# Kernel optimization log

Measured on AMD Instinct MI355X. Metric: run time of the kernel, lower is better.

The kernel has to match this reference:

```python
"""Hybrid decoder layer with parallel head groups (Hymba-style integration).

One layer = pre-RMSNorm -> ONE combined input projection whose columns are split
between two token mixers that read the same normalised input:
  * Conformer convolution group (512 channels): GLU -> causal depthwise conv (width 31)
    -> LayerNorm over channels -> swish (the final pointwise projection is the conv
    group's row block of the shared output projection)
  * Native-sparse-attention group (8 query heads x 64, 2 KV groups): compressed-block,
    selected-block top-k (gathered) and sliding-window branches, each with its own K/V,
    combined per head by sigmoid gates; ALiBi distance penalties in every branch.
Group outputs are concatenated -> ONE output projection -> residual add;
then pre-RMSNorm squared-ReLU MLP -> residual add; final RMSNorm.

Input  x: (BATCH, SEQ, D_MODEL) float32
Output  : (BATCH, SEQ, D_MODEL)
"""
import jax, jax.numpy as jnp
from jax import lax

D_MODEL = 1024
BATCH = 8
SEQ = 4096
DEPTH = 1

D_CONV = 512
CONV_WIDTH = 31
N_HEADS = 8
HEAD_DIM = 64
N_KV = 2
HPG = N_HEADS // N_KV
D_ATTN = N_HEADS * HEAD_DIM
D_KV = N_KV * HEAD_DIM
N_BRANCH = 3
D_IN = 2 * D_CONV + D_ATTN + 2 * N_BRANCH * D_KV + N_BRANCH * N_HEADS
CMP_BLOCK = 32
CMP_STRIDE = 16
CMP_HIDDEN = 256
SEL_BLOCK = 64
SEL_TOP = 16
WINDOW = 512
Q_CHUNK = 64
D_FF = 4 * D_MODEL
EPS = 1e-6
NEG = -1e30
FORCE = 1e30


def rmsnorm(x, g):
    xf = x.astype(jnp.float32)
    y = xf * lax.rsqrt(jnp.mean(xf * xf, axis=-1, keepdims=True) + EPS)
    return (y * g.astype(jnp.float32)).astype(x.dtype)


def layernorm(x, g, b):
    xf = x.astype(jnp.float32)
    mu = jnp.mean(xf, axis=-1, keepdims=True)
    var = jnp.mean(jnp.square(xf - mu), axis=-1, keepdims=True)
    y = (xf - mu) * lax.rsqrt(var + EPS)
    return (y * g.astype(jnp.float32) + b.astype(jnp.float32)).astype(x.dtype)


def alibi_slopes(n):
    return jnp.exp2(-8.0 * jnp.arange(1, n + 1, dtype=jnp.float32) / n)


def conformer_conv(u_val, u_gate, dw_w, dw_b, ln_g, ln_b):
    u = u_val * jax.nn.sigmoid(u_gate)
    y = lax.conv_general_dilated(
        u, dw_w.astype(u.dtype), window_strides=(1,), padding=[(CONV_WIDTH - 1, 0)],
        dimension_numbers=("NWC", "WIO", "NWC"), feature_group_count=D_CONV) + dw_b
    y = layernorm(y, ln_g, ln_b)
    return jax.nn.silu(y)


def compress(kv, pe, w1, w2):
    B, G, T, dh = kv.shape
    ch = kv.reshape(B, G, T // CMP_STRIDE, CMP_STRIDE, dh)
    blocks = jnp.concatenate([ch[:, :, :-1], ch[:, :, 1:]], axis=3) + pe
    flat = blocks.reshape(B, G, blocks.shape[2], CMP_BLOCK * dh)
    return jax.nn.gelu(flat @ w1) @ w2


def nsa_attention(q, k_cmp, v_cmp, k_sel, v_sel, k_win, v_win, gates,
                  ck_pe, ck_w1, ck_w2, cv_pe, cv_w1, cv_w2):
    B, G, _, T, dh = q.shape
    n_chunks = T // Q_CHUNK
    n_sel = T // SEL_BLOCK
    n_top = min(SEL_TOP, n_sel)
    kc = compress(k_cmp, ck_pe, ck_w1, ck_w2)
    vc = compress(v_cmp, cv_pe, cv_w1, cv_w2)
    n_cmp = kc.shape[2]
    c_idx = jnp.arange(n_cmp)
    cmp_pos = c_idx * CMP_STRIDE + (CMP_BLOCK - 1)
    j_idx = jnp.arange(n_sel)
    overlap = ((c_idx[:, None] * CMP_STRIDE < (j_idx[None, :] + 1) * SEL_BLOCK)
               & (c_idx[:, None] * CMP_STRIDE + CMP_BLOCK > j_idx[None, :] * SEL_BLOCK)
               ).astype(jnp.float32)
    kb = k_sel.reshape(B, G, n_sel, SEL_BLOCK, dh)
    vb = v_sel.reshape(B, G, n_sel, SEL_BLOCK, dh)
    kw = jnp.pad(k_win, ((0, 0), (0, 0), (WINDOW, 0), (0, 0)))
    vw = jnp.pad(v_win, ((0, 0), (0, 0), (WINDOW, 0), (0, 0)))
    slopes = alibi_slopes(N_HEADS).reshape(1, G, HPG, 1, 1)
    scale = HEAD_DIM ** -0.5
    bi = jnp.arange(B)[:, None, None, None]
    gi = jnp.arange(G)[None, :, None, None]

    def chunk(ci):
        q0 = ci * Q_CHUNK
        qc = lax.dynamic_slice_in_dim(q, q0, Q_CHUNK, axis=3) * scale
        gc = lax.dynamic_slice_in_dim(gates, q0, Q_CHUNK, axis=3)
        t = q0 + jnp.arange(Q_CHUNK)

        s = jnp.einsum("bghqd,bgcd->bghqc", qc, kc).astype(jnp.float32)
        dist = (t[:, None] - cmp_pos[None, :]).astype(jnp.float32)
        valid = dist >= 0
        s = jnp.where(valid, s - slopes * dist, NEG)
        p_cmp = jnp.where(valid, jax.nn.softmax(s, axis=-1), 0.0)
        o_cmp = jnp.einsum("bghqc,bgcd->bghqd", p_cmp, vc.astype(jnp.float32))

        imp = jnp.einsum("bghqc,cj->bgqj", p_cmp, overlap)
        jt = t // SEL_BLOCK
        future = j_idx[None, :] > jt[:, None]
        forced = ((j_idx[None, :] == 0) | (j_idx[None, :] == jt[:, None])
                  | (j_idx[None, :] == jt[:, None] - 1))
        imp = jnp.where(forced, FORCE, jnp.where(future, NEG, imp))
        _, idx = lax.top_k(imp, n_top)
        ks = kb[bi, gi, idx]
        vs = vb[bi, gi, idx]
        s_pos = idx[..., None] * SEL_BLOCK + jnp.arange(SEL_BLOCK)
        d = (t[None, None, :, None, None] - s_pos)[:, :, None].astype(jnp.float32)
        s = jnp.einsum("bghqd,bgqnkd->bghqnk", qc, ks).astype(jnp.float32)
        s = jnp.where(d >= 0, s - slopes[..., None] * d, NEG)
        s = s.reshape(B, G, HPG, Q_CHUNK, n_top * SEL_BLOCK)
        p_sel = jax.nn.softmax(s, axis=-1)
        o_sel = jnp.einsum("bghqm,bgqmd->bghqd", p_sel,
                           vs.reshape(B, G, Q_CHUNK, n_top * SEL_BLOCK, dh).astype(jnp.float32))

        kwc = lax.dynamic_slice_in_dim(kw, q0, WINDOW + Q_CHUNK, axis=2)
        vwc = lax.dynamic_slice_in_dim(vw, q0, WINDOW + Q_CHUNK, axis=2)
        w_pos = q0 - WINDOW + jnp.arange(WINDOW + Q_CHUNK)
        dw = (t[:, None] - w_pos[None, :]).astype(jnp.float32)
        valid_w = (dw >= 0) & (dw < WINDOW) & (w_pos >= 0)[None, :]
        s = jnp.einsum("bghqd,bgkd->bghqk", qc, kwc).astype(jnp.float32)
        s = jnp.where(valid_w, s - slopes * dw, NEG)
        p_win = jax.nn.softmax(s, axis=-1)
        o_win = jnp.einsum("bghqk,bgkd->bghqd", p_win, vwc.astype(jnp.float32))

        gf = gc.astype(jnp.float32)
        o = gf[..., 0:1] * o_cmp + gf[..., 1:2] * o_sel + gf[..., 2:3] * o_win
        return o.astype(q.dtype)

    outs = lax.map(chunk, jnp.arange(n_chunks))
    return outs.transpose(1, 0, 4, 2, 3, 5).reshape(B, T, N_HEADS * HEAD_DIM)


def hybrid_layer(x, norm1_g, w_in, dw_w, dw_b, cln_g, cln_b, ck_pe, ck_w1, ck_w2,
                 cv_pe, cv_w1, cv_w2, w_out, norm2_g, w_ff1, w_ff2):
    B, T, _ = x.shape
    h = rmsnorm(x, norm1_g)
    z = h @ w_in
    o1 = D_CONV
    o2 = 2 * D_CONV
    o3 = o2 + D_ATTN
    o4 = o3 + 2 * N_BRANCH * D_KV
    u_val, u_gate, q, kv, g = z[..., :o1], z[..., o1:o2], z[..., o2:o3], z[..., o3:o4], z[..., o4:]
    kv = kv.reshape(B, T, 2 * N_BRANCH, N_KV, HEAD_DIM).transpose(2, 0, 3, 1, 4)
    q = q.reshape(B, T, N_KV, HPG, HEAD_DIM).transpose(0, 2, 3, 1, 4)
    g = jax.nn.sigmoid(g).reshape(B, T, N_KV, HPG, N_BRANCH).transpose(0, 2, 3, 1, 4)
    conv_out = conformer_conv(u_val, u_gate, dw_w, dw_b, cln_g, cln_b)
    attn_out = nsa_attention(q, kv[0], kv[1], kv[2], kv[3], kv[4], kv[5], g,
                             ck_pe, ck_w1, ck_w2, cv_pe, cv_w1, cv_w2)
    x = x + jnp.concatenate([conv_out, attn_out], axis=-1) @ w_out
    h = rmsnorm(x, norm2_g)
    x = x + jnp.square(jax.nn.relu(h @ w_ff1)) @ w_ff2
    return x


def setup_inputs(seed: int = 0) -> dict:
    key = jax.random.key(seed)
    ks = jax.random.split(key, 20)
    L = DEPTH
    nrm = lambda k, shape, s: jax.random.normal(k, shape, jnp.float32) * s
    return {
        "x": jax.random.normal(ks[0], (BATCH, SEQ, D_MODEL), jnp.float32),
        "norm1_g": 1.0 + nrm(ks[1], (L, D_MODEL), 0.01),
        "w_in": nrm(ks[2], (L, D_MODEL, D_IN), D_MODEL ** -0.5),
        "dw_w": nrm(ks[3], (L, CONV_WIDTH, 1, D_CONV), CONV_WIDTH ** -0.5),
        "dw_b": nrm(ks[4], (L, D_CONV), 0.01),
        "cln_g": 1.0 + nrm(ks[5], (L, D_CONV), 0.01),
        "cln_b": nrm(ks[6], (L, D_CONV), 0.01),
        "ck_pe": nrm(ks[7], (L, CMP_BLOCK, HEAD_DIM), 0.1),
        "ck_w1": nrm(ks[8], (L, CMP_BLOCK * HEAD_DIM, CMP_HIDDEN), (CMP_BLOCK * HEAD_DIM) ** -0.5),
        "ck_w2": nrm(ks[9], (L, CMP_HIDDEN, HEAD_DIM), CMP_HIDDEN ** -0.5),
        "cv_pe": nrm(ks[10], (L, CMP_BLOCK, HEAD_DIM), 0.1),
        "cv_w1": nrm(ks[11], (L, CMP_BLOCK * HEAD_DIM, CMP_HIDDEN), (CMP_BLOCK * HEAD_DIM) ** -0.5),
        "cv_w2": nrm(ks[12], (L, CMP_HIDDEN, HEAD_DIM), CMP_HIDDEN ** -0.5),
        "w_out": nrm(ks[13], (L, D_CONV + D_ATTN, D_MODEL), (D_CONV + D_ATTN) ** -0.5),
        "norm2_g": 1.0 + nrm(ks[14], (L, D_MODEL), 0.01),
        "w_ff1": nrm(ks[15], (L, D_MODEL, D_FF), D_MODEL ** -0.5),
        "w_ff2": nrm(ks[16], (L, D_FF, D_MODEL), D_FF ** -0.5),
        "norm_f_g": 1.0 + nrm(ks[17], (D_MODEL,), 0.01),
    }


def reference(x, norm1_g, w_in, dw_w, dw_b, cln_g, cln_b, ck_pe, ck_w1, ck_w2,
              cv_pe, cv_w1, cv_w2, w_out, norm2_g, w_ff1, w_ff2, norm_f_g):
    for l in range(DEPTH):
        x = hybrid_layer(x, norm1_g[l], w_in[l], dw_w[l], dw_b[l], cln_g[l], cln_b[l],
                         ck_pe[l], ck_w1[l], ck_w2[l], cv_pe[l], cv_w1[l], cv_w2[l],
                         w_out[l], norm2_g[l], w_ff1[l], w_ff2[l])
    return rmsnorm(x, norm_f_g)
```

## Files before the change

kernel.hip:

```cpp
#include <hip/hip_runtime.h>
#include <hip/hip_cooperative_groups.h>
#include <cstdio>
namespace cg = cooperative_groups;

#define LAS __attribute__((address_space(3)))
#define DI __device__ __forceinline__
typedef unsigned short bf16_t;
typedef short bf16x8 __attribute__((ext_vector_type(8)));
typedef short s16x4 __attribute__((ext_vector_type(4)));
typedef float f32x4 __attribute__((ext_vector_type(4)));
typedef float f32x2 __attribute__((ext_vector_type(2)));
typedef float f32x16 __attribute__((ext_vector_type(16)));
typedef unsigned u32x4 __attribute__((ext_vector_type(4)));
typedef unsigned u32x2 __attribute__((ext_vector_type(2)));
typedef __bf16 bf16v2 __attribute__((ext_vector_type(2)));

constexpr float LOG2E = 1.4426950408889634f;
constexpr float EPSN = 1e-6f;
constexpr int LDS_BYTES = 147456;
constexpr int MTOK = 32768, TSEQ = 4096, DM = 1024, DFF = 4096;
constexpr float QSCALE = 0.125f * LOG2E;

constexpr size_t MiB = 1024 * 1024;
constexpr size_t XCD_BAR_WORDS_C = 3456;
// ... 78 lines not shown
  __syncthreads();
  if (threadIdx.x == 0) {
    unsigned* bar = b.bar;
    __builtin_amdgcn_s_waitcnt(0);
    unsigned nloc = b.st[0], nx = b.st[1];
    if (nloc == 0u) { xcd_barrier_complete(bar, b.x, nloc, nx); b.st[0] = nloc; b.st[1] = nx; }
    const unsigned old = xb_add(&bar[XB_XSUB(b.x)], 1u);
    const unsigned gen = old / nloc;
    if (old + 1u == (gen + 1u) * nloc) {
      __builtin_amdgcn_fence(__ATOMIC_RELEASE, "agent");
      asm volatile("s_waitcnt vmcnt(0)" ::: "memory");
      const unsigned og = xb_add(&bar[XB_TOP], 1u);
      const unsigned tg = og / nx;
      if (og + 1u == (tg + 1u) * nx) xb_add(&bar[XB_TOPGEN], 1u);
      else XB_SPIN(xb_ld(&bar[XB_TOPGEN]) == tg, bar);
      __builtin_amdgcn_fence(__ATOMIC_ACQUIRE, "agent");
      xb_add(&bar[XB_XGEN(b.x)], 1u);
      asm volatile("s_waitcnt vmcnt(0)" ::: "memory");
    } else {
      XB_SPIN(xb_ld(&bar[XB_XGEN(b.x)]) == gen, bar);
      __builtin_amdgcn_fence(__ATOMIC_ACQUIRE, "agent");
      asm volatile("s_waitcnt vmcnt(0)" ::: "memory");
    }
  }
  __syncthreads();
}
namespace pg8 {
constexpr int BM = 256, BK = 64, HALF = 128, HTB = HALF * BK * 2, STAGE_BYTES = 8 * HTB, NXCD = 8, WGM = 8;
DI int lds_byte(int r, int c) { const int st = (r >> 4) * 2 + (c >> 5), rr = r & 15, cc = c & 31, ob = rr * 64 + cc * 2; return st * 1024 + (ob ^ (((ob >> 9) & 1) << 5)); }
DI void stage_rc(int b, int& R, int& C) { const int st = b / 1024, sb = b % 1024, swz = sb ^ (((sb >> 9) & 1) << 5); R = (st >> 1) * 16 + swz / 64; C = (st & 1) * 32 + (swz % 64) / 2; }
DI int perm32(int rho) { const int n = rho >> 4, i = rho & 15; return 8 * (i >> 2) + 4 * n + (i & 3); }

struct Unit { int pm, pn; };
struct Gemm { const bf16_t* A; const bf16_t* Bt; int lda, ldb, K; size_t tstepA, tstepB; };

struct StaticOrder {
  int nM, nN, nwg, G, c;
  DI void init(int M, int N, int G_, int c_) { nM = M / BM; nN = N / BM; nwg = nM * nN; G = G_; c = c_; }
  DI bool next(int i, Unit& u) const {
    const long L = (long)i * G + c; if (L >= nwg) return false;
    int wgid = (int)L; { const int q = nwg / NXCD, r = nwg % NXCD, xcd = wgid % NXCD, off = wgid / NXCD; wgid = (xcd < r ? xcd * (q + 1) : r * (q + 1) + (xcd - r) * q) + off; }
    const int nig = WGM * nN, gid = wgid / nig, fm = gid * WGM, gsz = (nM - fm) < WGM ? (nM - fm) : WGM;
    u.pm = fm + ((wgid % nig) % gsz); u.pn = (wgid % nig) / gsz; return true;
  }
};
struct SingleUnit {
  int pm, pn;
  DI bool next(int i, Unit& u) const { if (i != 0) return false; u.pm = pm; u.pn = pn; return true; }
};

template <class Epi, class Sched, bool ALIGN_EPI = false, bool SP2 = false>
DI void gemm_phase(LAS unsigned char* lds, const Gemm g, const Sched& S, const Epi& E) {
  const int tid = get_tid(), wid = __builtin_amdgcn_readfirstlane(tid >> 6), lane = tid & 63, wr = wid >> 2, wc = wid & 3, fr = lane & 15, fq = lane >> 4;
  const int K = g.K, nt = K / BK;
  unsigned voffA[2], voffB[2];
#pragma unroll
  for (int i = 0; i < 2; ++i) { int R, C; stage_rc(tid * 16 + i * 8192, R, C); const int Rb = Epi::PERM ? ((R & ~31) + perm32(R & 31)) : R;
    voffA[i] = (unsigned)(R * g.lda + C) * 2u; voffB[i] = (unsigned)(Rb * g.ldb + C) * 2u; }
  const size_t kstep = (size_t)(BK * 2);
  const size_t hstepA = (size_t)HALF * g.lda * 2, hstepB = (size_t)HALF * g.ldb * 2;
  const unsigned ldsw = (unsigned)wid * 1024u;
  const int aoff = lds_byte(wr * 64 + fr, fq * 8), boff = lds_byte(wc * 32 + fr, fq * 8);
#define PG8_SA(b, h) (((b) * 2 + (h)) * HTB)
#define PG8_SB(b, h) ((4 + (b) * 2 + (h)) * HTB)
#define PG8_STAGE(bufoff, gbase, voff) do { _Pragma("unroll") for (int _i = 0; _i < 2; ++_i) \
    __builtin_amdgcn_global_load_lds((const unsigned*)((const char*)(gbase) + (voff)[_i]), (LAS unsigned*)(lds + (bufoff) + ldsw + _i * 8192), 16, 0, 0); } while (0)
#define PG8_LDA(dst, b, h) do { _Pragma("unroll") for (int m = 0; m < 4; ++m) _Pragma("unroll") for (int k = 0; k < 2; ++k) dst[m][k] = *(const LAS bf16x8*)(lds + PG8_SA(b, h) + aoff + m * 2048 + k * 1024); } while (0)
#define PG8_LDB(dst, b, h) do { _Pragma("unroll") for (int n = 0; n < 2; ++n) _Pragma("unroll") for (int k = 0; k < 2; ++k) dst[n][k] = *(const LAS bf16x8*)(lds + PG8_SB(b, h) + boff + n * 2048 + k * 1024); } while (0)
#define PG8_MMA(ai, bj, At, Bt) do { __builtin_amdgcn_s_setprio(1); _Pragma("unroll") for (int m = 0; m < 4; ++m) _Pragma("unroll") for (int n = 0; n < 2; ++n) _Pragma("unroll") for (int k = 0; k < 2; ++k) \
    acc[ai][bj][m][n] = __builtin_amdgcn_mfma_f32_16x16x32_bf16(Bt[n][k], At[m][k], acc[ai][bj][m][n], 0, 0, 0); __builtin_amdgcn_s_setprio(0); } while (0)
#define PG8_WAIT_V(n) asm volatile("s_waitcnt vmcnt(" #n ")" ::: "memory")
#define PG8_WAIT_L(n) asm volatile("s_waitcnt lgkmcnt(" #n ")" ::: "memory")
#define PG8_BAR __builtin_amdgcn_s_barrier()
#define PG8_SCHED __builtin_amdgcn_sched_barrier(0)
  Unit cur, nxt; int ui = 0;
  if (!S.next(0, cur)) return;
  f32x4 acc[2][2][4][2];
#pragma unroll
  for (int a = 0; a < 2; ++a)
#pragma unroll
    for (int b = 0; b < 2; ++b)
#pragma unroll
      for (int m = 0; m < 4; ++m)
#pragma unroll
        for (int n = 0; n < 2; ++n) acc[a][b][m][n] = (f32x4){0.f, 0.f, 0.f, 0.f};
  bf16x8 At[4][2], B0[2][2], B1[2][2];
  const char* cA = (const char*)g.A + (size_t)cur.pm * g.tstepA; const char* cB = (const char*)g.Bt + (size_t)cur.pn * g.tstepB;
  if constexpr (SP2) {
    PG8_STAGE(PG8_SB(0, 0), cB, voffB); PG8_STAGE(PG8_SB(0, 1), cB + hstepB, voffB); PG8_STAGE(PG8_SA(0, 0), cA, voffA); PG8_STAGE(PG8_SA(0, 1), cA + hstepA, voffA);
    if (wr == 1) PG8_BAR;
    PG8_WAIT_V(2); PG8_BAR;
    PG8_STAGE(PG8_SB(1, 0), cB + kstep, voffB); PG8_STAGE(PG8_SA(1, 0), cA + kstep, voffA); PG8_STAGE(PG8_SB(1, 1), cB + hstepB + kstep, voffB);
    PG8_WAIT_V(6); PG8_BAR;
  } else {
    PG8_STAGE(PG8_SB(0, 0), cB, voffB); PG8_STAGE(PG8_SA(0, 0), cA, voffA); PG8_STAGE(PG8_SB(0, 1), cB + hstepB, voffB); PG8_STAGE(PG8_SA(0, 1), cA + hstepA, voffA);
    if (wr == 1) PG8_BAR;
    PG8_WAIT_V(4); PG8_BAR;
    PG8_STAGE(PG8_SB(1, 0), cB + kstep, voffB); PG8_STAGE(PG8_SA(1, 0), cA + kstep, voffA); PG8_STAGE(PG8_SB(1, 1), cB + hstepB + kstep, voffB);
    PG8_WAIT_V(6); PG8_BAR;
  }
  for (;;) {
    const bool has_next = S.next(ui + 1, nxt);
    const char* nA = has_next ? (const char*)g.A + (size_t)nxt.pm * g.tstepA : cA; const char* nB = has_next ? (const char*)g.Bt + (size_t)nxt.pn * g.tstepB : cB;
    for (int t = 0; t < nt; t += 2) {
      const bool last = (t == nt - 2);
      const char* a1 = cA + (size_t)(t + 1) * kstep;
      const char* a2 = last ? nA : cA + (size_t)(t + 2) * kstep; const char* b2 = last ? nB : cB + (size_t)(t + 2) * kstep;
      const char* a3 = a2 + kstep; const char* b3 = b2 + kstep;
      if constexpr (SP2) {
        PG8_LDB(B0, 0, 0); PG8_LDB(B1, 0, 1); PG8_SCHED; PG8_LDA(At, 0, 0); PG8_STAGE(PG8_SA(1, 1), a1 + hstepA, voffA);
        PG8_WAIT_V(8); PG8_WAIT_L(0); PG8_BAR; PG8_MMA(0, 0, At, B0); PG8_MMA(0, 1, At, B1); PG8_BAR; PG8_SCHED;
        PG8_LDA(At, 0, 1); PG8_STAGE(PG8_SB(0, 0), b2, voffB); PG8_STAGE(PG8_SB(0, 1), b2 + hstepB, voffB); PG8_STAGE(PG8_SA(0, 0), a2, voffA);
        PG8_WAIT_V(8); PG8_WAIT_L(0); PG8_BAR; PG8_MMA(1, 0, At, B0); PG8_MMA(1, 1, At, B1); PG8_BAR; PG8_SCHED;
        PG8_LDB(B0, 1, 0); PG8_LDB(B1, 1, 1); PG8_SCHED; PG8_LDA(At, 1, 0); PG8_STAGE(PG8_SA(0, 1), a2 + hstepA, voffA);
        PG8_WAIT_V(8); PG8_WAIT_L(0); PG8_BAR; PG8_MMA(0, 0, At, B0); PG8_MMA(0, 1, At, B1); PG8_BAR; PG8_SCHED;
        PG8_LDA(At, 1, 1); PG8_STAGE(PG8_SB(1, 0), b3, voffB); PG8_STAGE(PG8_SB(1, 1), b3 + hstepB, voffB); PG8_STAGE(PG8_SA(1, 0), a3, voffA);
        PG8_WAIT_V(8); PG8_WAIT_L(0); PG8_BAR; PG8_MMA(1, 0, At, B0); PG8_MMA(1, 1, At, B1); PG8_BAR; PG8_SCHED;
      } else {
        PG8_LDB(B0, 0, 0); PG8_SCHED; PG8_LDA(At, 0, 0); PG8_STAGE(PG8_SA(1, 1), a1 + hstepA, voffA);
        PG8_WAIT_L(8); PG8_BAR; PG8_WAIT_L(0); PG8_MMA(0, 0, At, B0); PG8_BAR; PG8_SCHED;
        PG8_LDB(B1, 0, 1); PG8_STAGE(PG8_SB(0, 0), b2, voffB);
        PG8_BAR; PG8_WAIT_L(0); PG8_MMA(0, 1, At, B1); PG8_BAR;
        PG8_LDA(At, 0, 1); PG8_STAGE(PG8_SA(0, 0), a2, voffA);
        PG8_BAR; PG8_WAIT_L(0); PG8_MMA(1, 0, At, B0); PG8_BAR; PG8_SCHED;
        PG8_STAGE(PG8_SB(0, 1), b2 + hstepB, voffB);
        PG8_WAIT_V(6); PG8_BAR; PG8_MMA(1, 1, At, B1); PG8_BAR;
        PG8_LDB(B0, 1, 0); PG8_SCHED; PG8_LDA(At, 1, 0); PG8_STAGE(PG8_SA(0, 1), a2 + hstepA, voffA);
        PG8_WAIT_L(8); PG8_BAR; PG8_WAIT_L(0); PG8_MMA(0, 0, At, B0); PG8_BAR; PG8_SCHED;
        PG8_LDB(B1, 1, 1); PG8_STAGE(PG8_SB(1, 0), b3, voffB);
        PG8_BAR; PG8_WAIT_L(0); PG8_MMA(0, 1, At, B1); PG8_BAR;
        PG8_LDA(At, 1, 1); PG8_STAGE(PG8_SA(1, 0), a3, voffA);
        PG8_BAR; PG8_WAIT_L(0); PG8_MMA(1, 0, At, B0); PG8_BAR; PG8_SCHED;
        PG8_STAGE(PG8_SB(1, 1), b3 + hstepB, voffB);
        PG8_WAIT_V(6); PG8_BAR; PG8_MMA(1, 1, At, B1); PG8_BAR;
      }
    }
    if constexpr (ALIGN_EPI) { if (wr == 0) PG8_BAR; }
    if constexpr (!Epi::AFTER_DRAIN) { E(acc, cur, wr, wc, fr, fq); }
    if (!has_next) break;
#pragma unroll
    for (int a = 0; a < 2; ++a)
// ... 73 lines not shown
        float ss = 0.f;
#pragma unroll
        for (int bj = 0; bj < 2; ++bj) {
          const size_t off = (size_t)r * 1024 + u.pn * 256 + bj * 128 + wc * 32 + 8 * fq;
          const u32x4 xw = *(const u32x4*)(base + off);
          const f32x4 b0 = (f32x4){__uint_as_float(xw.x << 16), __uint_as_float(xw.x & 0xffff0000u), __uint_as_float(xw.y << 16), __uint_as_float(xw.y & 0xffff0000u)};
          const f32x4 b1 = (f32x4){__uint_as_float(xw.z << 16), __uint_as_float(xw.z & 0xffff0000u), __uint_as_float(xw.w << 16), __uint_as_float(xw.w & 0xffff0000u)};
          const f32x4 v0 = acc[ai][bj][m][0] + b0, v1 = acc[ai][bj][m][1] + b1;
          if (WRITE_IO) { *(f32x4*)(io + off) = v0; *(f32x4*)(io + off + 4) = v1; }
          if (WRITE_B) { u32x4 w; w.x = pk2(v0[0], v0[1]); w.y = pk2(v0[2], v0[3]); w.z = pk2(v1[0], v1[1]); w.w = pk2(v1[2], v1[3]); *(u32x4*)(xb + off) = w; }
          ss += (v0[0] * v0[0] + v0[1] * v0[1]) + (v0[2] * v0[2] + v0[3] * v0[3]) + (v1[0] * v1[0] + v1[1] * v1[1]) + (v1[2] * v1[2] + v1[3] * v1[3]);
        }
        ss += __shfl_xor(ss, 16); ss += __shfl_xor(ss, 32);
        if (fq == 0) atomicAdd(ssq + r, ss);
      }
  }
};
struct EpiFF1 {
  static constexpr bool PERM = true, AFTER_DRAIN = false;
  const float* ssq; bf16_t* hid;
  DI void operator()(const f32x4 (&acc)[2][2][4][2], const pg8::Unit& u, int wr, int wc, int fr, int fq) const {
#pragma unroll
    for (int ai = 0; ai < 2; ++ai)
#pragma unroll
      for (int m = 0; m < 4; ++m) {
        const int r = u.pm * 256 + ai * 128 + wr * 64 + m * 16 + fr;
        const float s = __builtin_amdgcn_rsqf(ssq[r] * (1.0f / 1024.0f) + EPSN);
#pragma unroll
        for (int bj = 0; bj < 2; ++bj) {
          f32x4 v0 = acc[ai][bj][m][0] * s, v1 = acc[ai][bj][m][1] * s;
#pragma unroll
          for (int j = 0; j < 4; ++j) { const float a = fmaxf(v0[j], 0.f), b = fmaxf(v1[j], 0.f); v0[j] = a * a; v1[j] = b * b; }
          u32x4 w; w.x = pk2(v0[0], v0[1]); w.y = pk2(v0[2], v0[3]); w.z = pk2(v1[0], v1[1]); w.w = pk2(v1[2], v1[3]);
          st_nt((u32x4*)(hid + (size_t)r * HIDP + u.pn * 256 + bj * 128 + wc * 32 + 8 * fq), w);
        }
      }
  }
};
struct EpiFinal {
  static constexpr bool PERM = true, AFTER_DRAIN = false;
  const bf16_t* xb; float* io; float* ssq; unsigned* cnt; const float* gn; int fuse;
  DI void operator()(f32x4 (&acc)[2][2][4][2], const pg8::Unit& u, int wr, int wc, int fr, int fq) const {
#pragma unroll
    for (int ai = 0; ai < 2; ++ai)
#pragma unroll
      for (int m = 0; m < 4; ++m) {
        const int r = u.pm * 256 + ai * 128 + wr * 64 + m * 16 + fr;
        float ss = 0.f;
#pragma unroll
        for (int bj = 0; bj < 2; ++bj) {
          const size_t off = (size_t)r * 1024 + u.pn * 256 + bj * 128 + wc * 32 + 8 * fq;
          const u32x4 xw = *(const u32x4*)(xb + off);
          const f32x4 b0 = (f32x4){__uint_as_float(xw.x << 16), __uint_as_float(xw.x & 0xffff0000u), __uint_as_float(xw.y << 16), __uint_as_float(xw.y & 0xffff0000u)};
          const f32x4 b1 = (f32x4){__uint_as_float(xw.z << 16), __uint_as_float(xw.z & 0xffff0000u), __uint_as_float(xw.w << 16), __uint_as_float(xw.w & 0xffff0000u)};
          const f32x4 v0 = acc[ai][bj][m][0] + b0, v1 = acc[ai][bj][m][1] + b1;
          acc[ai][bj][m][0] = v0; acc[ai][bj][m][1] = v1;
          if (!fuse) { *(f32x4*)(io + off) = v0; *(f32x4*)(io + off + 4) = v1; }
          ss += (v0[0] * v0[0] + v0[1] * v0[1]) + (v0[2] * v0[2] + v0[3] * v0[3]) + (v1[0] * v1[0] + v1[1] * v1[1]) + (v1[2] * v1[2] + v1[3] * v1[3]);
        }
        ss += __shfl_xor(ss, 16); ss += __shfl_xor(ss, 32);
        if (fq == 0) atomicAdd(ssq + r, ss);
      }
    if (!fuse) return;
    asm volatile("s_waitcnt vmcnt(0)" ::: "memory");
    unsigned* c = cnt + 64 * (u.pm * 2 + wr);
    if (fr == 0 && fq == 0) __hip_atomic_fetch_add(c, 1u, __ATOMIC_RELAXED, __HIP_MEMORY_SCOPE_AGENT);
    { unsigned sp = 0; while ((unsigned)__builtin_amdgcn_readfirstlane(__hip_atomic_load(c, __ATOMIC_RELAXED, __HIP_MEMORY_SCOPE_AGENT)) < 16u) { __builtin_amdgcn_s_sleep(2); if (++sp > (1u << 22)) break; } }
// ... 40 lines not shown
    __syncthreads();
    f32x4 o[2][4];
#pragma unroll
    for (int mb = 0; mb < 2; ++mb)
#pragma unroll
      for (int nb = 0; nb < 4; ++nb) o[mb][nb] = (f32x4){0.f, 0.f, 0.f, 0.f};
    bf16x8 wf[8][4];
#pragma unroll
    for (int ks = 0; ks < 8; ++ks)
#pragma unroll
      for (int nb = 0; nb < 4; ++nb) wf[ks][nb] = *(const bf16x8*)(w2t + (16 * nb + fr) * 256 + 32 * ks + 8 * fq);
#pragma unroll
    for (int ks = 0; ks < 8; ++ks) {
      bf16x8 hf[2];
#pragma unroll
      for (int mb = 0; mb < 2; ++mb) hf[mb] = *(const LAS bf16x8*)(lds + (32 * wid + 16 * mb + fr) * HSTR + (32 * ks + 8 * fq) * 2);
#pragma unroll
      for (int mb = 0; mb < 2; ++mb)
#pragma unroll
        for (int nb = 0; nb < 4; ++nb) o[mb][nb] = __builtin_amdgcn_mfma_f32_16x16x32_bf16(wf[ks][nb], hf[mb], o[mb][nb], 0, 0, 0);
    }
#pragma unroll
    for (int mb = 0; mb < 2; ++mb)
#pragma unroll
      for (int nb = 0; nb < 4; ++nb) {
        const int row = 32 * wid + 16 * mb + fr;
        u32x2 w; w.x = pk2(o[mb][nb][0], o[mb][nb][1]); w.y = pk2(o[mb][nb][2], o[mb][nb][3]);
        *(u32x2*)(outp + ((size_t)u.pm * 256 + row) * 64 + 16 * nb + 4 * fq) = w;
      }
    __syncthreads();
  }
};

struct TJob { const float* src; bf16_t* dst; const float* g; int K, N, kt, nt, ldd; };
DI TJob transpose_job(const Params& p, int job) {
  unsigned char* ws = p.ws; TJob t;
  if (job < 640) t = TJob{p.w_in, (bf16_t*)(ws + OFF_WIN), p.norm1_g, 1024, 2328, job / 40, job % 40, 1024};
  else if (job < 896) { const int j = job - 640; t = TJob{p.w_out, (bf16_t*)(ws + OFF_WOUT), nullptr, 1024, 1024, j / 16, j % 16, 1024}; }
  else if (job < 1920) { const int j = job - 896; t = TJob{p.w_ff1, (bf16_t*)(ws + OFF_WFF1), p.norm2_g, 1024, 4096, j / 64, j % 64, 1024}; }
  else if (job < 2944) { const int j = job - 1920; t = TJob{p.w_ff2, (bf16_t*)(ws + OFF_WFF2P), nullptr, 4096, 1024, j / 16, j % 16, HIDP}; }
  else if (job < 3072) { const int j = job - 2944; t = TJob{p.ck_w1, (bf16_t*)(ws + OFF_CW1), nullptr, 2048, 256, j / 4, j % 4, 2048}; }
  else if (job < 3200) { const int j = job - 3072; t = TJob{p.cv_w1, (bf16_t*)(ws + OFF_CW1) + 256 * 2048, nullptr, 2048, 256, j / 4, j % 4, 2048}; }
  else if (job < 3204) { const int j = job - 3200; t = TJob{p.ck_w2, (bf16_t*)(ws + OFF_CW2), nullptr, 256, 64, j, 0, 256}; }
  else { const int j = job - 3204; t = TJob{p.cv_w2, (bf16_t*)(ws + OFF_CW2) + 64 * 256, nullptr, 256, 64, j, 0, 256}; }
  return t;
}
DI void transpose_pair(const TJob& ta, const TJob& tb, bool has_b, LAS float* tl) {
  const int tid = get_tid();
  f32x4 va[2], vb[2];
#pragma unroll
  for (int i = 0; i < 2; ++i) {
    const int idx = tid + 512 * i, row = idx >> 4, c4 = idx & 15;
    { const int n = ta.nt * 64 + 4 * c4; va[i] = (f32x4){0.f, 0.f, 0.f, 0.f}; if (n < ta.N) va[i] = *(const f32x4*)(ta.src + (size_t)(ta.kt * 64 + row) * ta.N + n); if (ta.g) va[i] = va[i] * ta.g[ta.kt * 64 + row]; }
    vb[i] = (f32x4){0.f, 0.f, 0.f, 0.f};
    if (has_b) { const int n = tb.nt * 64 + 4 * c4; if (n < tb.N) vb[i] = *(const f32x4*)(tb.src + (size_t)(tb.kt * 64 + row) * tb.N + n); if (tb.g) vb[i] = vb[i] * tb.g[tb.kt * 64 + row]; }
  }
#pragma unroll
  for (int i = 0; i < 2; ++i) {
    const int idx = tid + 512 * i, row = idx >> 4, c4 = idx & 15;
#pragma unroll
    for (int e = 0; e < 4; ++e) { tl[row * 65 + 4 * c4 + e] = va[i][e]; tl[4160 + row * 65 + 4 * c4 + e] = vb[i][e]; }
  }
  __syncthreads();
  {
    const int nrow = tid >> 3, kc = tid & 7;
    float e[8];
#pragma unroll
    for (int j = 0; j < 8; ++j) e[j] = tl[(8 * kc + j) * 65 + nrow];
    u32x4 w; w.x = pk2(e[0], e[1]); w.y = pk2(e[2], e[3]); w.z = pk2(e[4], e[5]); w.w = pk2(e[6], e[7]);
    *(u32x4*)(ta.dst + (size_t)(ta.nt * 64 + nrow) * ta.ldd + ta.kt * 64 + 8 * kc) = w;
    if (has_b) {
#pragma unroll
      for (int j = 0; j < 8; ++j) e[j] = tl[4160 + (8 * kc + j) * 65 + nrow];
      w.x = pk2(e[0], e[1]); w.y = pk2(e[2], e[3]); w.z = pk2(e[4], e[5]); w.w = pk2(e[6], e[7]);
      *(u32x4*)(tb.dst + (size_t)(tb.nt * 64 + nrow) * tb.ldd + tb.kt * 64 + 8 * kc) = w;
    }
  }
  __syncthreads();
}

DI void p0_prologue(const Params& p, LAS unsigned char* lds) {
  const int tid = get_tid(), lane = tid & 63, wid = tid >> 6, G = gridDim.x, bx = blockIdx.x;
  unsigned char* ws = p.ws;
  {
    bf16_t* xb = (bf16_t*)(ws + OFF_XB); float* rs1 = (float*)(ws + OFF_RS1);
    for (int r0 = (bx * 8 + wid) * 4; r0 < MTOK; r0 += G * 32) {
      f32x4 a[4][2], c[4][2];
#pragma unroll
      for (int rr = 0; rr < 4; ++rr)
#pragma unroll
        for (int i = 0; i < 2; ++i) { const float* s = p.x + (size_t)(r0 + rr) * 1024 + (lane + 64 * i) * 8; a[rr][i] = __builtin_nontemporal_load((const f32x4*)s); c[rr][i] = __builtin_nontemporal_load((const f32x4*)(s + 4)); }
#pragma unroll
      for (int rr = 0; rr < 4; ++rr) {
        float ss = 0.f;
#pragma unroll
        for (int i = 0; i < 2; ++i) {
          const f32x4 av = a[rr][i], bv = c[rr][i];
          ss += (av[0] * av[0] + av[1] * av[1]) + (av[2] * av[2] + av[3] * av[3]) + (bv[0] * bv[0] + bv[1] * bv[1]) + (bv[2] * bv[2] + bv[3] * bv[3]);
          u32x4 w; w.x = pk2(av[0], av[1]); w.y = pk2(av[2], av[3]); w.z = pk2(bv[0], bv[1]); w.w = pk2(bv[2], bv[3]);
          *(u32x4*)(xb + (size_t)(r0 + rr) * 1024 + (lane + 64 * i) * 8) = w;
        }
        ss = wave_sum(ss);
        if (lane == 0) rs1[r0 + rr] = __builtin_amdgcn_rsqf(ss * (1.0f / 1024.0f) + EPSN);
      }
    }
  }
  { float* z = (float*)(ws + OFF_SSQ2); for (int i = bx * 512 + tid; i < 2 * MTOK; i += G * 512) z[i] = 0.f; }
  for (int pair = bx; pair < 256; pair += G) {
// ... 397 lines not shown
  {
    const unsigned long long wm = causal & ~((1ull << jlo) - 1ull);
    float m_run = 0.f, l_run = 0.f;
    attn_branch<3>(gl, cnt, tgt, Kwin, Vwin, wm, qf, slope2, tq, jt, 0ull, m_run, l_run, 0.f, O, slab);
    const float lt = l_run + __shfl_xor(l_run, 32);
    const float sc = lt > 0.f ? g_win / lt : 0.f;
#pragma unroll
    for (int db = 0; db < 2; ++db)
#pragma unroll
      for (int gi = 0; gi < 4; ++gi) {
        const f32x4 v = *(const f32x4*)(osc + 32 * db + 8 * gi) + (f32x4){O[db][4 * gi], O[db][4 * gi + 1], O[db][4 * gi + 2], O[db][4 * gi + 3]} * sc;
        u32x2 w; w.x = pk2(v[0], v[1]); w.y = pk2(v[2], v[3]);
        *(u32x2*)(cat + mrow * 1024 + 512 + head * 64 + 32 * db + 8 * gi + 4 * h) = w;
      }
  }
}

__global__ void __launch_bounds__(512, 2) fwd_megakernel(Params p) {
  extern __shared__ __attribute__((aligned(16))) unsigned char smem[];
  LAS unsigned char* lds = (LAS unsigned char*)smem;
  cg::grid_group grid = cg::this_grid();
  const int G = gridDim.x, bx = blockIdx.x;
  unsigned char* ws = p.ws;
  if (p.ws == nullptr) grid.sync();
  volatile LAS unsigned* bst = (volatile LAS unsigned*)(lds + LDS_BYTES - 16);
  if (threadIdx.x == 0) { bst[0] = 0u; bst[1] = 0u; }
  __syncthreads();
  const XcdBarrier gbar = xcd_barrier_post((unsigned*)(ws + OFF_BAR), bst);

  p0_prologue(p, lds);
  xcd_barrier(gbar);

  {
    pg8::Gemm g{(const bf16_t*)(ws + OFF_XB), (const bf16_t*)(ws + OFF_WIN), 1024, 1024, 1024, (size_t)256 * 1024 * 2, (size_t)256 * 1024 * 2};
    pg8::StaticOrder S; S.init(MTOK, 2560, G, bx);
    Epi1 E{(const float*)(ws + OFF_RS1), (bf16_t*)(ws + OFF_B), (bf16_t*)(ws + OFF_Q), (bf16_t*)(ws + OFF_KV), (float*)(ws + OFF_GATES)};
    pg8::gemm_phase<Epi1, pg8::StaticOrder, true, true>(lds, g, S, E);
  }
  xcd_barrier(gbar);

  {
    const int ncmp = (G > 64) ? 32 : 0;
    if (bx < ncmp) {
      const int kv = bx >> 4, pm = bx & 15;
      pg8::Gemm g{(const bf16_t*)(ws + OFF_KV) + (size_t)kv * 16 * 4096 * 64, (const bf16_t*)(ws + OFF_CW1) + (size_t)kv * 256 * 2048, 1024, 2048, 2048, (size_t)4096 * 64 * 2, 0};
      pg8::SingleUnit S{pm, 0};
      EpiCmp E{(const float*)(ws + OFF_CB1) + kv * 256, (const bf16_t*)(ws + OFF_CW2) + kv * 64 * 256, (bf16_t*)(ws + (kv ? OFF_VC : OFF_KC))};
      pg8::gemm_phase<EpiCmp, pg8::SingleUnit, false, true>(lds, g, S, E);
    } else {
      conv_load_taps(p, lds);
      for (int tile = bx - ncmp; tile < 1024; tile += G - ncmp) conv_tile(p, lds, tile);
    }
    if (ncmp == 0) {
      for (int un = bx; un < 32; un += G) {
        const int kv = un >> 4, pm = un & 15;
        pg8::Gemm g{(const bf16_t*)(ws + OFF_KV) + (size_t)kv * 16 * 4096 * 64, (const bf16_t*)(ws + OFF_CW1) + (size_t)kv * 256 * 2048, 1024, 2048, 2048, (size_t)4096 * 64 * 2, 0};
        pg8::SingleUnit S{pm, 0};
        EpiCmp E{(const float*)(ws + OFF_CB1) + kv * 256, (const bf16_t*)(ws + OFF_CW2) + kv * 64 * 256, (bf16_t*)(ws + (kv ? OFF_VC : OFF_KC))};
        pg8::gemm_phase<EpiCmp, pg8::SingleUnit, false, true>(lds, g, S, E);
      }
    }
  }
  xcd_barrier(gbar);

  {
    const int tid3 = get_tid(), grp = __builtin_amdgcn_readfirstlane(tid3 >> 8);
    if (tid3 < 2) *(LAS unsigned*)(lds + A_CNT + 16 * tid3) = 0u;
    __syncthreads();
    unsigned tgt = 0u;
    const int gt3 = tid3 & 255, lane3 = tid3 & 63;
    const unsigned xcc = xb_xcc_id();
    LAS unsigned* cnt3 = (LAS unsigned*)(lds + A_CNT + 16 * grp);
    if (gt3 == 0) *(LAS int*)(lds + A_NXT + 16 * grp) = queue_pop((unsigned*)(ws + OFF_QCNT), xcc);
    group_sync(cnt3, tgt, lane3);
    int enc = *(const LAS int*)(lds + A_NXT + 16 * grp);
    group_sync(cnt3, tgt, lane3);
    while (enc >= 0) { int nenc = -1; attn_item(p, lds, grp, tgt, enc, nenc, xcc); enc = nenc; }
  }
  xcd_barrier(gbar);

  {
    pg8::Gemm g{(const bf16_t*)(ws + OFF_CAT), (const bf16_t*)(ws + OFF_WOUT), 1024, 1024, 1024, (size_t)256 * 1024 * 2, (size_t)256 * 1024 * 2};
    pg8::StaticOrder S; S.init(MTOK, 1024, G, bx);
    EpiRes<false, true> E{(const bf16_t*)(ws + OFF_XB), p.out, (bf16_t*)(ws + OFF_B), (float*)(ws + OFF_SSQ2)};
    pg8::gemm_phase<EpiRes<false, true>, pg8::StaticOrder, true, true>(lds, g, S, E);
  }
  xcd_barrier(gbar);

  {
    pg8::Gemm g{(const bf16_t*)(ws + OFF_B), (const bf16_t*)(ws + OFF_WFF1), 1024, 1024, 1024, (size_t)256 * 1024 * 2, (size_t)256 * 1024 * 2};
    pg8::StaticOrder S; S.init(MTOK, 4096, G, bx);
    EpiFF1 E{(const float*)(ws + OFF_SSQ2), (bf16_t*)(ws + OFF_H)};
    pg8::gemm_phase<EpiFF1, pg8::StaticOrder, false, true>(lds, g, S, E);
  }
  xcd_barrier(gbar);

  const int fuse_final = (G == 256) ? 1 : 0;
  {
    pg8::Gemm g{(const bf16_t*)(ws + OFF_H), (const bf16_t*)(ws + OFF_WFF2P), HIDP, HIDP, 4096, (size_t)256 * HIDP * 2, (size_t)256 * HIDP * 2};
    pg8::StaticOrder S; S.init(MTOK, 1024, G, bx);
    EpiFinal E{(const bf16_t*)(ws + OFF_B), p.out, (float*)(ws + OFF_SSQ3), (unsigned*)(ws + OFF_PCNT), p.norm_f_g, fuse_final};
    pg8::gemm_phase<EpiFinal, pg8::StaticOrder, true, true>(lds, g, S, E);
  }
  if (!fuse_final) {
    xcd_barrier(gbar);
    const int tid = get_tid(), lane = tid & 63, wid = tid >> 6;
    const float* ssq = (const float*)(ws + OFF_SSQ3);
    f32x4 gn[4];
#pragma unroll
    for (int i = 0; i < 4; ++i) gn[i] = *(const f32x4*)(p.norm_f_g + (lane + 64 * i) * 4);
    for (int r = bx * 8 + wid; r < MTOK; r += G * 8) {
      const float s = __builtin_amdgcn_rsqf(ssq[r] * (1.0f / 1024.0f) + EPSN);
      float* row = p.out + (size_t)r * 1024;
#pragma unroll
      for (int i = 0; i < 4; ++i) { f32x4 v = *(const f32x4*)(row + (lane + 64 * i) * 4); v = v * s * gn[i]; *(f32x4*)(row + (lane + 64 * i) * 4) = v; }
    }
  }
}

extern "C" void kernel_launch(void* const* d_in, const int* in_sizes, int n_in, void* d_out, int out_size, void* d_ws, size_t ws_size, hipStream_t stream) {
  constexpr size_t kDynLds = LDS_BYTES;
  static int grid_blocks = 0;
  if (!grid_blocks) {
    int dev = 0, cus = 0, per_cu = 0;
    (void)hipGetDevice(&dev);
    (void)hipDeviceGetAttribute(&cus, hipDeviceAttributeMultiprocessorCount, dev);
    (void)hipFuncSetAttribute((const void*)fwd_megakernel, hipFuncAttributeMaxDynamicSharedMemorySize, (int)kDynLds);
    (void)hipOccupancyMaxActiveBlocksPerMultiprocessor(&per_cu, (const void*)fwd_megakernel, 512, kDynLds);
    if (per_cu < 1) fprintf(stderr, "kernel_launch: occupancy query says %d blocks per CU\n", per_cu);
    grid_blocks = cus > 0 ? cus : 256;
    if (ws_size < WS_END) fprintf(stderr, "kernel_launch: workspace too small: %zu < %zu\n", ws_size, (size_t)WS_END);
  }
// ... 12 lines not shown
```

Before: 1.125 ms.

## Store FF hidden activations and FF2 weights in blocked tile layout

The FF1 epilogue now writes the squared-ReLU hidden activations, and the weight transpose now writes the FF2 weights, in a blocked layout of 256-row by 64-column tiles that are contiguous in memory. The GEMM struct gains separate per-operand K-step strides so the FF2 GEMM can walk these 32 KB contiguous tiles with lda=64. This is meant to replace strided row loads over the padded HIDP leading dimension with contiguous tile reads, improving DRAM and cache locality for the largest GEMM. It adds layout-specific indexing that must stay consistent between producer and consumer, and the FF1 stores become scattered across tiles.

```diff
diff --git a/kernel.hip b/kernel.hip
--- a/kernel.hip
+++ b/kernel.hip
@@ -134,7 +134,7 @@
 DI int perm32(int rho) { const int n = rho >> 4, i = rho & 15; return 8 * (i >> 2) + 4 * n + (i & 3); }
 
 struct Unit { int pm, pn; };
-struct Gemm { const bf16_t* A; const bf16_t* Bt; int lda, ldb, K; size_t tstepA, tstepB; };
+struct Gemm { const bf16_t* A; const bf16_t* Bt; int lda, ldb, K; size_t tstepA, tstepB, kstepA, kstepB; };
 
 struct StaticOrder {
   int nM, nN, nwg, G, c;
@@ -159,7 +159,7 @@
 #pragma unroll
   for (int i = 0; i < 2; ++i) { int R, C; stage_rc(tid * 16 + i * 8192, R, C); const int Rb = Epi::PERM ? ((R & ~31) + perm32(R & 31)) : R;
     voffA[i] = (unsigned)(R * g.lda + C) * 2u; voffB[i] = (unsigned)(Rb * g.ldb + C) * 2u; }
-  const size_t kstep = (size_t)(BK * 2);
+  const size_t kstepA = g.kstepA, kstepB = g.kstepB;
   const size_t hstepA = (size_t)HALF * g.lda * 2, hstepB = (size_t)HALF * g.ldb * 2;
   const unsigned ldsw = (unsigned)wid * 1024u;
   const int aoff = lds_byte(wr * 64 + fr, fq * 8), boff = lds_byte(wc * 32 + fr, fq * 8);
@@ -192,13 +192,13 @@
     PG8_STAGE(PG8_SB(0, 0), cB, voffB); PG8_STAGE(PG8_SB(0, 1), cB + hstepB, voffB); PG8_STAGE(PG8_SA(0, 0), cA, voffA); PG8_STAGE(PG8_SA(0, 1), cA + hstepA, voffA);
     if (wr == 1) PG8_BAR;
     PG8_WAIT_V(2); PG8_BAR;
-    PG8_STAGE(PG8_SB(1, 0), cB + kstep, voffB); PG8_STAGE(PG8_SA(1, 0), cA + kstep, voffA); PG8_STAGE(PG8_SB(1, 1), cB + hstepB + kstep, voffB);
+    PG8_STAGE(PG8_SB(1, 0), cB + kstepB, voffB); PG8_STAGE(PG8_SA(1, 0), cA + kstepA, voffA); PG8_STAGE(PG8_SB(1, 1), cB + hstepB + kstepB, voffB);
     PG8_WAIT_V(6); PG8_BAR;
   } else {
     PG8_STAGE(PG8_SB(0, 0), cB, voffB); PG8_STAGE(PG8_SA(0, 0), cA, voffA); PG8_STAGE(PG8_SB(0, 1), cB + hstepB, voffB); PG8_STAGE(PG8_SA(0, 1), cA + hstepA, voffA);
     if (wr == 1) PG8_BAR;
     PG8_WAIT_V(4); PG8_BAR;
-    PG8_STAGE(PG8_SB(1, 0), cB + kstep, voffB); PG8_STAGE(PG8_SA(1, 0), cA + kstep, voffA); PG8_STAGE(PG8_SB(1, 1), cB + hstepB + kstep, voffB);
+    PG8_STAGE(PG8_SB(1, 0), cB + kstepB, voffB); PG8_STAGE(PG8_SA(1, 0), cA + kstepA, voffA); PG8_STAGE(PG8_SB(1, 1), cB + hstepB + kstepB, voffB);
     PG8_WAIT_V(6); PG8_BAR;
   }
   for (;;) {
@@ -206,9 +206,9 @@
     const char* nA = has_next ? (const char*)g.A + (size_t)nxt.pm * g.tstepA : cA; const char* nB = has_next ? (const char*)g.Bt + (size_t)nxt.pn * g.tstepB : cB;
     for (int t = 0; t < nt; t += 2) {
       const bool last = (t == nt - 2);
-      const char* a1 = cA + (size_t)(t + 1) * kstep;
-      const char* a2 = last ? nA : cA + (size_t)(t + 2) * kstep; const char* b2 = last ? nB : cB + (size_t)(t + 2) * kstep;
-      const char* a3 = a2 + kstep; const char* b3 = b2 + kstep;
+      const char* a1 = cA + (size_t)(t + 1) * kstepA;
+      const char* a2 = last ? nA : cA + (size_t)(t + 2) * kstepA; const char* b2 = last ? nB : cB + (size_t)(t + 2) * kstepB;
+      const char* a3 = a2 + kstepA; const char* b3 = b2 + kstepB;
       if constexpr (SP2) {
         PG8_LDB(B0, 0, 0); PG8_LDB(B1, 0, 1); PG8_SCHED; PG8_LDA(At, 0, 0); PG8_STAGE(PG8_SA(1, 1), a1 + hstepA, voffA);
         PG8_WAIT_V(8); PG8_WAIT_L(0); PG8_BAR; PG8_MMA(0, 0, At, B0); PG8_MMA(0, 1, At, B1); PG8_BAR; PG8_SCHED;
@@ -348,7 +348,8 @@
 #pragma unroll
           for (int j = 0; j < 4; ++j) { const float a = fmaxf(v0[j], 0.f), b = fmaxf(v1[j], 0.f); v0[j] = a * a; v1[j] = b * b; }
           u32x4 w; w.x = pk2(v0[0], v0[1]); w.y = pk2(v0[2], v0[3]); w.z = pk2(v1[0], v1[1]); w.w = pk2(v1[2], v1[3]);
-          st_nt((u32x4*)(hid + (size_t)r * HIDP + u.pn * 256 + bj * 128 + wc * 32 + 8 * fq), w);
+          { const int c = u.pn * 256 + bj * 128 + wc * 32 + 8 * fq;
+            st_nt((u32x4*)(hid + ((((size_t)u.pm * 64 + (c >> 6)) * 256 + (r & 255)) * 64 + (c & 63))), w); }
         }
       }
   }
@@ -455,17 +456,17 @@
   }
 };
 
-struct TJob { const float* src; bf16_t* dst; const float* g; int K, N, kt, nt, ldd; };
+struct TJob { const float* src; bf16_t* dst; const float* g; int K, N, kt, nt, ldd, blk; };
 DI TJob transpose_job(const Params& p, int job) {
   unsigned char* ws = p.ws; TJob t;
-  if (job < 640) t = TJob{p.w_in, (bf16_t*)(ws + OFF_WIN), p.norm1_g, 1024, 2328, job / 40, job % 40, 1024};
-  else if (job < 896) { const int j = job - 640; t = TJob{p.w_out, (bf16_t*)(ws + OFF_WOUT), nullptr, 1024, 1024, j / 16, j % 16, 1024}; }
-  else if (job < 1920) { const int j = job - 896; t = TJob{p.w_ff1, (bf16_t*)(ws + OFF_WFF1), p.norm2_g, 1024, 4096, j / 64, j % 64, 1024}; }
-  else if (job < 2944) { const int j = job - 1920; t = TJob{p.w_ff2, (bf16_t*)(ws + OFF_WFF2P), nullptr, 4096, 1024, j / 16, j % 16, HIDP}; }
-  else if (job < 3072) { const int j = job - 2944; t = TJob{p.ck_w1, (bf16_t*)(ws + OFF_CW1), nullptr, 2048, 256, j / 4, j % 4, 2048}; }
-  else if (job < 3200) { const int j = job - 3072; t = TJob{p.cv_w1, (bf16_t*)(ws + OFF_CW1) + 256 * 2048, nullptr, 2048, 256, j / 4, j % 4, 2048}; }
-  else if (job < 3204) { const int j = job - 3200; t = TJob{p.ck_w2, (bf16_t*)(ws + OFF_CW2), nullptr, 256, 64, j, 0, 256}; }
-  else { const int j = job - 3204; t = TJob{p.cv_w2, (bf16_t*)(ws + OFF_CW2) + 64 * 256, nullptr, 256, 64, j, 0, 256}; }
+  if (job < 640) t = TJob{p.w_in, (bf16_t*)(ws + OFF_WIN), p.norm1_g, 1024, 2328, job / 40, job % 40, 1024, 0};
+  else if (job < 896) { const int j = job - 640; t = TJob{p.w_out, (bf16_t*)(ws + OFF_WOUT), nullptr, 1024, 1024, j / 16, j % 16, 1024, 0}; }
+  else if (job < 1920) { const int j = job - 896; t = TJob{p.w_ff1, (bf16_t*)(ws + OFF_WFF1), p.norm2_g, 1024, 4096, j / 64, j % 64, 1024, 0}; }
+  else if (job < 2944) { const int j = job - 1920; t = TJob{p.w_ff2, (bf16_t*)(ws + OFF_WFF2P), nullptr, 4096, 1024, j / 16, j % 16, 4096, 1}; }
+  else if (job < 3072) { const int j = job - 2944; t = TJob{p.ck_w1, (bf16_t*)(ws + OFF_CW1), nullptr, 2048, 256, j / 4, j % 4, 2048, 0}; }
+  else if (job < 3200) { const int j = job - 3072; t = TJob{p.cv_w1, (bf16_t*)(ws + OFF_CW1) + 256 * 2048, nullptr, 2048, 256, j / 4, j % 4, 2048, 0}; }
+  else if (job < 3204) { const int j = job - 3200; t = TJob{p.ck_w2, (bf16_t*)(ws + OFF_CW2), nullptr, 256, 64, j, 0, 256, 0}; }
+  else { const int j = job - 3204; t = TJob{p.cv_w2, (bf16_t*)(ws + OFF_CW2) + 64 * 256, nullptr, 256, 64, j, 0, 256, 0}; }
   return t;
 }
 DI void transpose_pair(const TJob& ta, const TJob& tb, bool has_b, LAS float* tl) {
@@ -491,12 +492,12 @@
 #pragma unroll
     for (int j = 0; j < 8; ++j) e[j] = tl[(8 * kc + j) * 65 + nrow];
     u32x4 w; w.x = pk2(e[0], e[1]); w.y = pk2(e[2], e[3]); w.z = pk2(e[4], e[5]); w.w = pk2(e[6], e[7]);
-    *(u32x4*)(ta.dst + (size_t)(ta.nt * 64 + nrow) * ta.ldd + ta.kt * 64 + 8 * kc) = w;
+    { const int n = ta.nt * 64 + nrow; const size_t di = ta.blk ? ((((size_t)(n >> 8) * (ta.K >> 6) + ta.kt) * 256 + (n & 255)) * 64 + 8 * kc) : ((size_t)n * ta.ldd + ta.kt * 64 + 8 * kc); *(u32x4*)(ta.dst + di) = w; }
     if (has_b) {
 #pragma unroll
       for (int j = 0; j < 8; ++j) e[j] = tl[4160 + (8 * kc + j) * 65 + nrow];
       w.x = pk2(e[0], e[1]); w.y = pk2(e[2], e[3]); w.z = pk2(e[4], e[5]); w.w = pk2(e[6], e[7]);
-      *(u32x4*)(tb.dst + (size_t)(tb.nt * 64 + nrow) * tb.ldd + tb.kt * 64 + 8 * kc) = w;
+      { const int n = tb.nt * 64 + nrow; const size_t di = tb.blk ? ((((size_t)(n >> 8) * (tb.K >> 6) + tb.kt) * 256 + (n & 255)) * 64 + 8 * kc) : ((size_t)n * tb.ldd + tb.kt * 64 + 8 * kc); *(u32x4*)(tb.dst + di) = w; }
     }
   }
   __syncthreads();
@@ -960,7 +961,7 @@
   xcd_barrier(gbar);
 
   {
-    pg8::Gemm g{(const bf16_t*)(ws + OFF_XB), (const bf16_t*)(ws + OFF_WIN), 1024, 1024, 1024, (size_t)256 * 1024 * 2, (size_t)256 * 1024 * 2};
+    pg8::Gemm g{(const bf16_t*)(ws + OFF_XB), (const bf16_t*)(ws + OFF_WIN), 1024, 1024, 1024, (size_t)256 * 1024 * 2, (size_t)256 * 1024 * 2, 128, 128};
     pg8::StaticOrder S; S.init(MTOK, 2560, G, bx);
     Epi1 E{(const float*)(ws + OFF_RS1), (bf16_t*)(ws + OFF_B), (bf16_t*)(ws + OFF_Q), (bf16_t*)(ws + OFF_KV), (float*)(ws + OFF_GATES)};
     pg8::gemm_phase<Epi1, pg8::StaticOrder, true, true>(lds, g, S, E);
@@ -971,7 +972,7 @@
     const int ncmp = (G > 64) ? 32 : 0;
     if (bx < ncmp) {
       const int kv = bx >> 4, pm = bx & 15;
-      pg8::Gemm g{(const bf16_t*)(ws + OFF_KV) + (size_t)kv * 16 * 4096 * 64, (const bf16_t*)(ws + OFF_CW1) + (size_t)kv * 256 * 2048, 1024, 2048, 2048, (size_t)4096 * 64 * 2, 0};
+      pg8::Gemm g{(const bf16_t*)(ws + OFF_KV) + (size_t)kv * 16 * 4096 * 64, (const bf16_t*)(ws + OFF_CW1) + (size_t)kv * 256 * 2048, 1024, 2048, 2048, (size_t)4096 * 64 * 2, 0, 128, 128};
       pg8::SingleUnit S{pm, 0};
       EpiCmp E{(const float*)(ws + OFF_CB1) + kv * 256, (const bf16_t*)(ws + OFF_CW2) + kv * 64 * 256, (bf16_t*)(ws + (kv ? OFF_VC : OFF_KC))};
       pg8::gemm_phase<EpiCmp, pg8::SingleUnit, false, true>(lds, g, S, E);
@@ -982,7 +983,7 @@
     if (ncmp == 0) {
       for (int un = bx; un < 32; un += G) {
         const int kv = un >> 4, pm = un & 15;
-        pg8::Gemm g{(const bf16_t*)(ws + OFF_KV) + (size_t)kv * 16 * 4096 * 64, (const bf16_t*)(ws + OFF_CW1) + (size_t)kv * 256 * 2048, 1024, 2048, 2048, (size_t)4096 * 64 * 2, 0};
+        pg8::Gemm g{(const bf16_t*)(ws + OFF_KV) + (size_t)kv * 16 * 4096 * 64, (const bf16_t*)(ws + OFF_CW1) + (size_t)kv * 256 * 2048, 1024, 2048, 2048, (size_t)4096 * 64 * 2, 0, 128, 128};
         pg8::SingleUnit S{pm, 0};
         EpiCmp E{(const float*)(ws + OFF_CB1) + kv * 256, (const bf16_t*)(ws + OFF_CW2) + kv * 64 * 256, (bf16_t*)(ws + (kv ? OFF_VC : OFF_KC))};
         pg8::gemm_phase<EpiCmp, pg8::SingleUnit, false, true>(lds, g, S, E);
@@ -1008,7 +1009,7 @@
   xcd_barrier(gbar);
 
   {
-    pg8::Gemm g{(const bf16_t*)(ws + OFF_CAT), (const bf16_t*)(ws + OFF_WOUT), 1024, 1024, 1024, (size_t)256 * 1024 * 2, (size_t)256 * 1024 * 2};
+    pg8::Gemm g{(const bf16_t*)(ws + OFF_CAT), (const bf16_t*)(ws + OFF_WOUT), 1024, 1024, 1024, (size_t)256 * 1024 * 2, (size_t)256 * 1024 * 2, 128, 128};
     pg8::StaticOrder S; S.init(MTOK, 1024, G, bx);
     EpiRes<false, true> E{(const bf16_t*)(ws + OFF_XB), p.out, (bf16_t*)(ws + OFF_B), (float*)(ws + OFF_SSQ2)};
     pg8::gemm_phase<EpiRes<false, true>, pg8::StaticOrder, true, true>(lds, g, S, E);
@@ -1016,7 +1017,7 @@
   xcd_barrier(gbar);
 
   {
-    pg8::Gemm g{(const bf16_t*)(ws + OFF_B), (const bf16_t*)(ws + OFF_WFF1), 1024, 1024, 1024, (size_t)256 * 1024 * 2, (size_t)256 * 1024 * 2};
+    pg8::Gemm g{(const bf16_t*)(ws + OFF_B), (const bf16_t*)(ws + OFF_WFF1), 1024, 1024, 1024, (size_t)256 * 1024 * 2, (size_t)256 * 1024 * 2, 128, 128};
     pg8::StaticOrder S; S.init(MTOK, 4096, G, bx);
     EpiFF1 E{(const float*)(ws + OFF_SSQ2), (bf16_t*)(ws + OFF_H)};
     pg8::gemm_phase<EpiFF1, pg8::StaticOrder, false, true>(lds, g, S, E);
@@ -1025,7 +1026,7 @@
 
   const int fuse_final = (G == 256) ? 1 : 0;
   {
-    pg8::Gemm g{(const bf16_t*)(ws + OFF_H), (const bf16_t*)(ws + OFF_WFF2P), HIDP, HIDP, 4096, (size_t)256 * HIDP * 2, (size_t)256 * HIDP * 2};
+    pg8::Gemm g{(const bf16_t*)(ws + OFF_H), (const bf16_t*)(ws + OFF_WFF2P), 64, 64, 4096, (size_t)2 * MiB, (size_t)2 * MiB, 32768, 32768};
     pg8::StaticOrder S; S.init(MTOK, 1024, G, bx);
     EpiFinal E{(const bf16_t*)(ws + OFF_B), p.out, (float*)(ws + OFF_SSQ3), (unsigned*)(ws + OFF_PCNT), p.norm_f_g, fuse_final};
     pg8::gemm_phase<EpiFinal, pg8::StaticOrder, true, true>(lds, g, S, E);
```

After: 1.119 ms. No clear change (-0.6%).
